# Optimization experiments

Measured on AMD Instinct MI355X. Metric: run time of the kernel, lower is better.

## Reference

```python
import functools
import jax, jax.numpy as jnp
from jax import lax

D_MODEL = 1024
BATCH = 2
SEQ = 16384
DEPTH = 4
DEC_BATCH = 16
DEC_SEQ = 32
PAST_LEN = 2048

CHUNK = 64
Q_BLOCK = 128
MIX_WIDTH = D_MODEL
SB_WIDTH = MIX_WIDTH // 2
RET_WIDTH = MIX_WIDTH - SB_WIDTH
SB_HEAD_DIM = 64
SB_HEADS = SB_WIDTH // SB_HEAD_DIM
RET_HEAD_DIM = 128
RET_HEADS = RET_WIDTH // RET_HEAD_DIM
IN_SPLITS = (SB_WIDTH, 2 * SB_WIDTH, 3 * SB_WIDTH, 3 * SB_WIDTH + RET_WIDTH,
             3 * SB_WIDTH + 2 * RET_WIDTH, 3 * SB_WIDTH + 3 * RET_WIDTH)
IN_WIDTH = 3 * SB_WIDTH + 4 * RET_WIDTH
D_FF = ((8 * D_MODEL + 3 * 256 - 1) // (3 * 256)) * 256
N_MOD = 6
ROPE_BASE = 10000.0
EPS = 1e-6


def rms_norm(x, g):
    xf = x.astype(jnp.float32)
    y = xf * lax.rsqrt(jnp.mean(xf * xf, axis=-1, keepdims=True) + EPS)
    return (y * g.astype(jnp.float32)).astype(x.dtype)


def rotary(x, pos):
    half = x.shape[-1] // 2
    inv = ROPE_BASE ** (-jnp.arange(half, dtype=jnp.float32) / half)
    ang = pos.astype(jnp.float32)[:, None] * inv[None, :]
    cos, sin = jnp.cos(ang)[:, None, :], jnp.sin(ang)[:, None, :]
    xf = x.astype(jnp.float32)
    x1, x2 = xf[..., :half], xf[..., half:]
    return jnp.concatenate([x1 * cos - x2 * sin, x1 * sin + x2 * cos], axis=-1).astype(x.dtype)


def retention_log_decay():
    return jnp.log1p(-jnp.exp2(-5.0 - jnp.arange(RET_HEADS, dtype=jnp.float32)))


def modulation(c, w_ada, b_ada):
    mod = jax.nn.silu(c) @ w_ada + b_ada
    return tuple(m[:, None, :] for m in jnp.split(mod, N_MOD, axis=-1))


def project_heads(h, w_in, pos):
    B, T, _ = h.shape
    q_sb, k_sb, v_sb, q_r, k_r, v_r, gate = jnp.split(h @ w_in, IN_SPLITS, axis=-1)
    q_sb = q_sb.reshape(B, T, SB_HEADS, SB_HEAD_DIM)
    k_sb = k_sb.reshape(B, T, SB_HEADS, SB_HEAD_DIM)
    v_sb = v_sb.reshape(B, T, SB_HEADS, SB_HEAD_DIM)
    q_r = rotary(q_r.reshape(B, T, RET_HEADS, RET_HEAD_DIM), pos)
    k_r = rotary(k_r.reshape(B, T, RET_HEADS, RET_HEAD_DIM), pos) * (RET_HEAD_DIM ** -0.5)
    v_r = v_r.reshape(B, T, RET_HEADS, RET_HEAD_DIM)
    return q_sb, k_sb, v_sb, q_r, k_r, v_r, gate


def stick_breaking_weights(z, mask, cum):
    log_1m = jnp.where(mask, jax.nn.log_sigmoid(-z), 0.0)
    between = lax.cumsum(log_1m, axis=3, reverse=True) - log_1m + cum[..., None]
    w = jnp.where(mask, jnp.exp(jax.nn.log_sigmoid(z) + between), 0.0)
    return w, jnp.sum(log_1m, axis=3)


def stick_breaking_prompt(q, k, v):
    B, S, H, d = q.shape
    scale = d ** -0.5
    local = jnp.arange(Q_BLOCK)
    diag_mask = local[None, :] < local[:, None]

    def query_block(i):
        qi = lax.dynamic_slice_in_dim(q, i * Q_BLOCK, Q_BLOCK, axis=1)

        def cond(carry):
            return carry[0] >= 0

        def body(carry):
            j, acc, cum = carry
            kj = lax.dynamic_slice_in_dim(k, j * Q_BLOCK, Q_BLOCK, axis=1)
            vj = lax.dynamic_slice_in_dim(v, j * Q_BLOCK, Q_BLOCK, axis=1)
            z = jnp.einsum('bqhd,bkhd->bhqk', qi, kj, preferred_element_type=jnp.float32) * scale
            mask = jnp.logical_or(j < i, diag_mask)
            w, block_sum = stick_breaking_weights(z, mask, cum)
            acc = acc + jnp.einsum('bhqk,bkhd->bqhd', w, vj.astype(jnp.float32))
            return j - 1, acc, cum + block_sum

        init = (i, jnp.zeros((B, Q_BLOCK, H, d), jnp.float32),
                jnp.zeros((B, H, Q_BLOCK), jnp.float32))
        _, acc, _ = lax.while_loop(cond, body, init)
        return acc.astype(q.dtype)

    blocks = lax.map(query_block, jnp.arange(S // Q_BLOCK, dtype=jnp.int32))
    return blocks.transpose(1, 0, 2, 3, 4).reshape(B, S, H, d)


def stick_breaking_dense(q, k, v, q_pos, k_pos):
    z = jnp.einsum('bqhd,bkhd->bhqk', q, k, preferred_element_type=jnp.float32) * (q.shape[-1] ** -0.5)
    mask = k_pos[None, :] < q_pos[:, None]
    w, _ = stick_breaking_weights(z, mask, jnp.zeros(z.shape[:3], jnp.float32))
    return jnp.einsum('bhqk,bkhd->bqhd', w, v.astype(jnp.float32)).astype(q.dtype)


def retention_chunk(q, k, v, state, log_gamma):
    L = q.shape[1]
    q, k, v = (a.astype(jnp.float32) for a in (q, k, v))
    idx = jnp.arange(L, dtype=jnp.float32)
    diff = idx[:, None] - idx[None, :]
    decay = jnp.where(diff >= 0, jnp.exp(jnp.maximum(diff, 0.0)[None] * log_gamma[:, None, None]), 0.0)
    scores = jnp.einsum('blhd,bmhd->bhlm', q, k) * decay[None]
    inner = jnp.einsum('bhlm,bmhe->blhe', scores, v)
    q_decay = jnp.exp((idx + 1.0)[:, None] * log_gamma[None, :])
    cross = jnp.einsum('blhd,bhde->blhe', q, state) * q_decay[None, :, :, None]
    k_decay = jnp.exp((L - 1.0 - idx)[:, None] * log_gamma[None, :])
    new_state = (jnp.exp(L * log_gamma)[None, :, None, None] * state
                 + jnp.einsum('blhd,blhe->bhde', k * k_decay[None, :, :, None], v))
    return inner + cross, new_state


def retention_prompt(q, k, v):
    B, S, H, dk = q.shape
    dv = v.shape[-1]
    n_chunks = S // CHUNK
    log_gamma = retention_log_decay()

    def chunks(a):
        return a.reshape(B, n_chunks, CHUNK, H, a.shape[-1]).swapaxes(0, 1)

    def body(state, xs):
        o, state = retention_chunk(xs[0], xs[1], xs[2], state, log_gamma)
        return state, o

    state, o = lax.scan(body, jnp.zeros((B, H, dk, dv), jnp.float32), (chunks(q), chunks(k), chunks(v)))
    return o.swapaxes(0, 1).reshape(B, S, H, dv), state


def core_prompt(q_sb, k_sb, v_sb, q_r, k_r, v_r):
    o_sb = stick_breaking_prompt(q_sb, k_sb, v_sb)
    o_r, st = retention_prompt(q_r, k_r, v_r)
    return o_sb, o_r.astype(q_sb.dtype), (k_sb, v_sb, st.astype(q_sb.dtype))


def core_sample(cache_k, cache_v, state, q_sb, k_sb, v_sb, q_r, k_r, v_r):
    T = q_sb.shape[1]
    past = cache_k.shape[1]
    k_all = jnp.concatenate([cache_k.astype(k_sb.dtype), k_sb], axis=1)
    v_all = jnp.concatenate([cache_v.astype(v_sb.dtype), v_sb], axis=1)
    q_pos = past + jnp.arange(T)
    k_pos = jnp.arange(past + T)
    o_sb = stick_breaking_dense(q_sb, k_all, v_all, q_pos, k_pos)
    o_r, st = retention_chunk(q_r, k_r, v_r, state.astype(jnp.float32), retention_log_decay())
    return o_sb, o_r.astype(q_sb.dtype), (k_sb, v_sb, st.astype(q_sb.dtype))


def merge_heads(o_sb, o_ret, gate, g_sb, g_ret, w_out):
    B, T = o_sb.shape[:2]
    o_sb = rms_norm(o_sb.reshape(B, T, SB_WIDTH), g_sb)
    o_ret = rms_norm(o_ret, g_ret).reshape(B, T, RET_WIDTH) * jax.nn.silu(gate)
    return jnp.concatenate([o_sb, o_ret], axis=-1) @ w_out


def swiglu(h, w_ff_in, w_ff_out):
    g, u = jnp.split(h @ w_ff_in, 2, axis=-1)
    return (jax.nn.silu(g) * u) @ w_ff_out


def trunk_layer(x, c, pos, core, g_mix, g_ffn, w_ada, b_ada, w_in, g_sb, g_ret, w_out, w_ff_in, w_ff_out):
    sh1, sc1, gt1, sh2, sc2, gt2 = modulation(c, w_ada, b_ada)
    h = rms_norm(x, g_mix) * (1 + sc1) + sh1
    q_sb, k_sb, v_sb, q_r, k_r, v_r, gate = project_heads(h, w_in, pos)
    o_sb, o_ret, new_state = core(q_sb, k_sb, v_sb, q_r, k_r, v_r)
    x = x + gt1 * merge_heads(o_sb, o_ret, gate, g_sb, g_ret, w_out)
    h = rms_norm(x, g_ffn) * (1 + sc2) + sh2
    x = x + gt2 * swiglu(h, w_ff_in, w_ff_out)
    return x, new_state


def setup_inputs(seed: int = 0) -> dict:
    key = jax.random.key(seed)
    ks = jax.random.split(key, 18)

    def nrm(k, shape, s=1.0):
        return s * jax.random.normal(k, shape, jnp.float32)

    return {
        'x_prompt': nrm(ks[0], (BATCH, SEQ, D_MODEL)),
        'x_sample': nrm(ks[1], (DEC_BATCH, DEC_SEQ, D_MODEL)),
        'cache_sb_k': nrm(ks[2], (DEPTH, DEC_BATCH, PAST_LEN, SB_HEADS, SB_HEAD_DIM)),
        'cache_sb_v': nrm(ks[3], (DEPTH, DEC_BATCH, PAST_LEN, SB_HEADS, SB_HEAD_DIM)),
        'state_ret': nrm(ks[4], (DEPTH, DEC_BATCH, RET_HEADS, RET_HEAD_DIM, RET_HEAD_DIM), 0.5),
        'c_prompt': nrm(ks[5], (BATCH, D_MODEL)),
        'c_sample': nrm(ks[6], (DEC_BATCH, D_MODEL)),
        'g_norm_mix': 1.0 + nrm(ks[7], (DEPTH, D_MODEL), 0.02),
        'g_norm_ffn': 1.0 + nrm(ks[8], (DEPTH, D_MODEL), 0.02),
        'w_ada': nrm(ks[9], (DEPTH, D_MODEL, N_MOD * D_MODEL), 0.5 * D_MODEL ** -0.5),
        'b_ada': nrm(ks[10], (DEPTH, N_MOD * D_MODEL), 0.02),
        'w_in': nrm(ks[11], (DEPTH, D_MODEL, IN_WIDTH), D_MODEL ** -0.5),
        'g_sb_out': 1.0 + nrm(ks[12], (DEPTH, SB_WIDTH), 0.02),
        'g_ret_out': 1.0 + nrm(ks[13], (DEPTH, RET_HEADS, RET_HEAD_DIM), 0.02),
        'w_out': nrm(ks[14], (DEPTH, MIX_WIDTH, D_MODEL), MIX_WIDTH ** -0.5),
        'w_ff_in': nrm(ks[15], (DEPTH, D_MODEL, 2 * D_FF), D_MODEL ** -0.5),
        'w_ff_out': nrm(ks[16], (DEPTH, D_FF, D_MODEL), D_FF ** -0.5),
        'g_final': 1.0 + nrm(ks[17], (D_MODEL,), 0.02),
    }


def reference(x_prompt, x_sample, cache_sb_k, cache_sb_v, state_ret, c_prompt, c_sample,
              g_norm_mix, g_norm_ffn, w_ada, b_ada, w_in, g_sb_out, g_ret_out, w_out,
              w_ff_in, w_ff_out, g_final):
    pos_p = jnp.arange(x_prompt.shape[1])
    pos_s = cache_sb_k.shape[2] + jnp.arange(x_sample.shape[1])
    xp, xs = x_prompt, x_sample
    kp, vp, rp, ksm, vsm, rsm = [], [], [], [], [], []
    for l in range(DEPTH):
        weights = (g_norm_mix[l], g_norm_ffn[l], w_ada[l], b_ada[l], w_in[l], g_sb_out[l],
                   g_ret_out[l], w_out[l], w_ff_in[l], w_ff_out[l])
        xp, (k_new, v_new, r_new) = trunk_layer(xp, c_prompt, pos_p, core_prompt, *weights)
        kp.append(k_new)
        vp.append(v_new)
        rp.append(r_new)
        core_s = functools.partial(core_sample, cache_sb_k[l], cache_sb_v[l], state_ret[l])
        xs, (k_new, v_new, r_new) = trunk_layer(xs, c_sample, pos_s, core_s, *weights)
        ksm.append(k_new)
        vsm.append(v_new)
        rsm.append(r_new)
    y_prompt = rms_norm(xp, g_final)
    y_sample = rms_norm(xs, g_final)
    return (y_prompt, y_sample, jnp.stack(kp), jnp.stack(vp), jnp.stack(rp),
            jnp.stack(ksm), jnp.stack(vsm), jnp.stack(rsm))
```

## Files before the change

kernel.hip:

```cpp
#include <hip/hip_runtime.h>
#include <hip/hip_cooperative_groups.h>
#include <cstdio>
#include <cstdint>
namespace cg = cooperative_groups;
namespace pg8 {
#define PG8_LAS __attribute__((address_space(3)))
typedef unsigned short bf16_t;
typedef short bf16x8 __attribute__((ext_vector_type(8)));
typedef float f32x4 __attribute__((ext_vector_type(4)));
typedef unsigned u32x4 __attribute__((ext_vector_type(4)));
constexpr int BM = 256, BK = 64, HALF = 128, HTB = HALF * BK * 2  , STAGE_BYTES = 8 * HTB, NXCD = 8, WGM = 8;

__host__ __device__ __forceinline__ int lds_byte(int r, int c) { const int st = (r >> 4) * 2 + (c >> 5), rr = r & 15, cc = c & 31, ob = rr * 64 + cc * 2; return st * 1024 + (ob ^ (((ob >> 9) & 1) << 5)); }
__host__ __device__ __forceinline__ void stage_rc(int b, int& R, int& C) { const int st = b / 1024, sb = b % 1024, swz = sb ^ (((sb >> 9) & 1) << 5); R = (st >> 1) * 16 + swz / 64; C = (st & 1) * 32 + (swz % 64) / 2; }
__host__ __device__ __forceinline__ int perm32(int rho) { const int n = rho >> 4, i = rho & 15; return 8 * (i >> 2) + 4 * n + (i & 3); }

struct Unit { int pm, pn; };
struct Gemm { const bf16_t* A; const bf16_t* Bt; int M, N, K; };

struct StaticOrder {
    int nM, nN, nwg, G, c;
    __host__ __device__ void init(int M, int N, int G_, int c_) { nM = M / BM; nN = N / BM; nwg = nM * nN; G = G_; c = c_; }
    __host__ __device__ bool next(int i, Unit& u) const {
        const long L = (long)i * G + c; if (L >= nwg) return false;
// ... 138 lines not shown
        for (int a = 0; a < 2; ++a)
#pragma unroll
            for (int b = 0; b < 2; ++b)
#pragma unroll
                for (int m = 0; m < 4; ++m)
#pragma unroll
                    for (int n = 0; n < 2; ++n) acc[a][b][m][n] = (f32x4){0.f, 0.f, 0.f, 0.f};
        cur = nxt; cA = nA; cB = nB; ++ui;
        if constexpr (ALIGN_EPI) { if (wr == 1) PG8_BAR; }
    }
    PG8_WAIT_V(0);
    if constexpr (!ALIGN_EPI) { if (wr == 0) PG8_BAR; }
    PG8_BAR;
    if constexpr (Epi::AFTER_DRAIN) { E.fused(acc, cur, wr, wc, fr, fq, lds, wid, lane); S.done(cur); }
#undef PG8_SA
#undef PG8_SB
#undef PG8_STAGE
#undef PG8_LDA
#undef PG8_LDB
#undef PG8_MMA
#undef PG8_WAIT_V
#undef PG8_WAIT_L
#undef PG8_BAR
#undef PG8_SCHED
}
}

#define LAS __attribute__((address_space(3)))
typedef unsigned short bf16_t;
typedef short bf16x8 __attribute__((ext_vector_type(8)));
typedef float f32x4 __attribute__((ext_vector_type(4)));
typedef float f32x2 __attribute__((ext_vector_type(2)));
typedef float f32x16 __attribute__((ext_vector_type(16)));
typedef unsigned u32x4 __attribute__((ext_vector_type(4)));
typedef unsigned u32x2 __attribute__((ext_vector_type(2)));
#define MFMA32(a, b, c) __builtin_amdgcn_mfma_f32_32x32x16_bf16((a), (b), (c), 0, 0, 0)

constexpr int DM = 1024, SEQ = 16384, NBP = 2, DEPTH = 4, DB = 16, DS = 32, PAST = 2048;
constexpr int MP = NBP * SEQ, MS = DB * DS, MT = MP + MS;
constexpr int INW = 3584, DFF = 2816, NMOD = 6144, NBI = 18;
constexpr float EPS = 1e-6f;
constexpr size_t OFF_YP = 0, OFF_YS = 33554432, OFF_KP = 34078720, OFF_VP = 101187584, OFF_RP = 168296448,
                 OFF_KS = 168820736, OFF_VS = 169869312, OFF_RS = 170917888;
constexpr size_t MiB = 1u << 20;
constexpr size_t WS_MOD = 0, MOD_BYTES = 2 * MiB; constexpr size_t WS_CTR = 1820160;
constexpr size_t WS_BAR = 1802240;
constexpr size_t WS_ROPE = 2 * MiB;
constexpr size_t WS_WIN = 10 * MiB, WS_WOUT = 38 * MiB, WS_WFI = 46 * MiB, WS_WFO = 90 * MiB;
constexpr size_t WS_X = 112 * MiB;
constexpr size_t WS_H = 242 * MiB;
constexpr size_t WS_O = 307 * MiB;
constexpr size_t WS_QKV = 372 * MiB;
constexpr size_t WS_U = 600 * MiB;
constexpr size_t WS_END = 616 * MiB;
constexpr int LDS_BYTES = 147456;

struct Params { const float* in[18]; float* out; unsigned char* ws; };

typedef __bf16 bf16x2_t __attribute__((ext_vector_type(2)));
__device__ __forceinline__ unsigned pk2(float lo, float hi) { const f32x2 v = {lo, hi}; return __builtin_bit_cast(unsigned, __builtin_convertvector(v, bf16x2_t)); }
__device__ __forceinline__ unsigned f2bf(float f) { return pk2(f, 0.f) & 0xffffu; }
__device__ __forceinline__ float bf2f(unsigned h) { return __builtin_bit_cast(float, h << 16); }
__device__ __forceinline__ bf16x8 pack8(f32x4 a, f32x4 b) { u32x4 p; p.x = pk2(a.x, a.y); p.y = pk2(a.z, a.w); p.z = pk2(b.x, b.y); p.w = pk2(b.z, b.w); return __builtin_bit_cast(bf16x8, p); }
__device__ __forceinline__ float wave_sum(float v) {
#pragma unroll
    for (int o = 1; o < 64; o <<= 1) v += __shfl_xor(v, o);
    return v;
}
__device__ __forceinline__ float silu_f(float x) { return x * __builtin_amdgcn_rcpf(1.f + __expf(-x)); }
__device__ __forceinline__ int batch_of(int row) { return row < MP ? (row >> 14) : 2 + ((row - MP) >> 5); }

struct EpiQKV {
    static constexpr bool PERM = true, AFTER_DRAIN = false;
    bf16_t* QKV; float* out; int layer;
    __device__ __forceinline__ void operator()(const pg8::f32x4 (&acc)[2][2][4][2], const pg8::Unit& u, int wr, int wc, int fr, int fq) const {
        const int row0 = u.pm * 256 + wr * 64 + fr, col0 = u.pn * 256 + wc * 32 + 8 * fq;
        const bool kv = (u.pn >= 2 && u.pn < 6);
        const size_t vsel = (u.pn >= 4) ? 1 : 0;
        const size_t obase = (u.pm < 128) ? OFF_KP + vsel * (OFF_VP - OFF_KP) + (size_t)layer * MP * 512 + (size_t)row0 * 512
                                          : OFF_KS + vsel * (OFF_VS - OFF_KS) + (size_t)layer * MS * 512 + (size_t)(row0 - MP) * 512;
#pragma unroll
        for (int ai = 0; ai < 2; ++ai)
#pragma unroll
            for (int m = 0; m < 4; ++m) {
                const int row = row0 + ai * 128 + m * 16;
#pragma unroll
                for (int bj = 0; bj < 2; ++bj) {
                    const int col = col0 + bj * 128;
                    const pg8::f32x4 v0 = acc[ai][bj][m][0], v1 = acc[ai][bj][m][1];
                    u32x4 w; w.x = pg8::cvt_pk_bf16(v0[0], v0[1]); w.y = pg8::cvt_pk_bf16(v0[2], v0[3]); w.z = pg8::cvt_pk_bf16(v1[0], v1[1]); w.w = pg8::cvt_pk_bf16(v1[2], v1[3]);
                    *(u32x4*)(QKV + (size_t)row * INW + col) = w;
                    if (kv) {
                        const int c = col & 511;
                        float* dst = out + obase + (size_t)(ai * 128 + m * 16) * 512 + c;
                        *(pg8::f32x4*)dst = v0; *(pg8::f32x4*)(dst + 4) = v1;
                    }
                }
                asm volatile("" ::: "memory");
            }
    }
};
struct EpiResid {
    static constexpr bool PERM = false, AFTER_DRAIN = false;
    const float* base_p; const float* base_s;
    float* X; const float* gate;
    __device__ __forceinline__ void operator()(const pg8::f32x4 (&acc)[2][2][4][2], const pg8::Unit& u, int wr, int wc, int fr, int fq) const {
        const int col0 = u.pn * 256 + wc * 32 + 4 * fq;
        const bool uni = u.pm < 128;
        pg8::f32x4 gv[4];
        { const float* gr = gate + (size_t)batch_of(u.pm * 256 + wr * 64 + fr) * NMOD;
#pragma unroll
          for (int q = 0; q < 4; ++q) gv[q] = *(const pg8::f32x4*)(gr + col0 + (q >> 1) * 128 + (q & 1) * 16); }
#pragma unroll
        for (int grp = 0; grp < 4; ++grp) {
            const int ai = grp >> 1, m0 = (grp & 1) * 2;
            pg8::f32x4 bv[2][4];
#pragma unroll
            for (int mm = 0; mm < 2; ++mm) {
                const int row = u.pm * 256 + ai * 128 + wr * 64 + (m0 + mm) * 16 + fr;
                const float* br = base_p ? (row < MP ? base_p + (size_t)row * DM : base_s + (size_t)(row - MP) * DM) : X + (size_t)row * DM;
#pragma unroll
                for (int q = 0; q < 4; ++q) bv[mm][q] = *(const pg8::f32x4*)(br + col0 + (q >> 1) * 128 + (q & 1) * 16);
            }
#pragma unroll
            for (int mm = 0; mm < 2; ++mm) {
                const int m = m0 + mm, row = u.pm * 256 + ai * 128 + wr * 64 + m * 16 + fr;
                if (!uni) { const float* gr = gate + (size_t)batch_of(row) * NMOD;
#pragma unroll
                    for (int q = 0; q < 4; ++q) gv[q] = *(const pg8::f32x4*)(gr + col0 + (q >> 1) * 128 + (q & 1) * 16); }
                float* xr = X + (size_t)row * DM;
#pragma unroll
                for (int q = 0; q < 4; ++q) { const int bj = q >> 1, n = q & 1;
                    *(pg8::f32x4*)(xr + col0 + bj * 128 + n * 16) = bv[mm][q] + gv[q] * acc[ai][bj][m][n]; }
            }
            asm volatile("" ::: "memory");
        }
    }
};
struct EpiSwiGLU {
    static constexpr bool PERM = true, AFTER_DRAIN = false;
    bf16_t* ACT;
    __device__ __forceinline__ void operator()(const pg8::f32x4 (&acc)[2][2][4][2], const pg8::Unit& u, int wr, int wc, int fr, int fq) const {
        const int col0 = u.pn * 128 + wc * 32 + 8 * fq;
#pragma unroll
        for (int ai = 0; ai < 2; ++ai)
#pragma unroll
            for (int m = 0; m < 4; ++m) {
                const int row = u.pm * 256 + ai * 128 + wr * 64 + m * 16 + fr;
                const pg8::f32x4 g0 = acc[ai][0][m][0], g1 = acc[ai][0][m][1], u0 = acc[ai][1][m][0], u1 = acc[ai][1][m][1];
                float r[8];
#pragma unroll
                for (int j = 0; j < 4; ++j) { r[j] = silu_f(g0[j]) * u0[j]; r[4 + j] = silu_f(g1[j]) * u1[j]; }
                u32x4 w; w.x = pg8::cvt_pk_bf16(r[0], r[1]); w.y = pg8::cvt_pk_bf16(r[2], r[3]); w.z = pg8::cvt_pk_bf16(r[4], r[5]); w.w = pg8::cvt_pk_bf16(r[6], r[7]);
                *(u32x4*)(ACT + (size_t)row * DFF + col0) = w;
                asm volatile("" ::: "memory");
            }
    }
};


template <int NKS  , int UNR, class Epi>
__device__ __forceinline__ void sgemm_phase(LAS unsigned char* lds, const bf16_t* A  , int lda, const bf16_t* Bt, int K, int ncb,
                                            int tid, int lane, int wave, const Epi& E) {
    const int l32 = lane & 31, hf = lane >> 5;
    LAS float* red = (LAS float*)lds;
    const int kw0 = wave * NKS * 16 + hf * 8;
    for (int it = blockIdx.x; it < 16 * ncb; it += gridDim.x) {
        const int rb = it & 15, cb = it >> 4;
        int n0, n1; E.cols(cb, n0, n1);
        const bf16_t* ap = A + (size_t)(rb * 32 + l32) * lda + kw0;
        const bf16_t* b0p = Bt + (size_t)(n0 + l32) * K + kw0;
        const bf16_t* b1p = Bt + (size_t)(n1 + l32) * K + kw0;
        f32x16 c0, c1;
#pragma unroll
        for (int r = 0; r < 16; ++r) { c0[r] = 0.f; c1[r] = 0.f; }
#pragma unroll 1
        for (int kb = 0; kb < NKS; kb += UNR) {
            bf16x8 a[UNR], b0[UNR], b1[UNR];
#pragma unroll
            for (int j = 0; j < UNR; ++j) { a[j] = *(const bf16x8*)(ap + (kb + j) * 16); b0[j] = *(const bf16x8*)(b0p + (kb + j) * 16); b1[j] = *(const bf16x8*)(b1p + (kb + j) * 16); }
#pragma unroll
            for (int j = 0; j < UNR; ++j) { c0 = MFMA32(a[j], b0[j], c0); c1 = MFMA32(a[j], b1[j], c1); }
        }
        LAS float* rw = red + wave * 2176;
#pragma unroll
        for (int r = 0; r < 16; ++r) { const int row = (r >> 2) * 8 + hf * 4 + (r & 3); rw[row * 34 + l32] = c0[r]; rw[1088 + row * 34 + l32] = c1[r]; }
        __syncthreads();
        {
            const int row = tid >> 4, cc = (tid & 15) * 2;
            f32x2 g = {0.f, 0.f}, u = {0.f, 0.f};
#pragma unroll
            for (int w = 0; w < 8; ++w) { g += *(const LAS f32x2*)(red + w * 2176 + row * 34 + cc); u += *(const LAS f32x2*)(red + w * 2176 + 1088 + row * 34 + cc); }
            E(rb * 32 + row, n0 + cc, n1 + cc, g, u);
        }
        __syncthreads();
    }
}
struct SEpiQKV {
    bf16_t* QKV; float* out; int layer;
    __device__ __forceinline__ void cols(int cb, int& n0, int& n1) const { n0 = cb * 64; n1 = n0 + 32; }
    __device__ __forceinline__ void emit(int r, int c, f32x2 v) const {
        *(unsigned*)(QKV + (size_t)(MP + r) * INW + c) = pk2(v.x, v.y);
        if (c >= 512 && c < 1536) { const size_t off = (c < 1024 ? OFF_KS : OFF_VS) + ((size_t)layer * MS + r) * 512 + (c & 511); *(f32x2*)(out + off) = v; }
    }
    __device__ __forceinline__ void operator()(int r, int c0, int c1, f32x2 g, f32x2 u) const { emit(r, c0, g); emit(r, c1, u); }
};
struct SEpiResid {
    const float* base; float* Xs; const float* gate;
    __device__ __forceinline__ void cols(int cb, int& n0, int& n1) const { n0 = cb * 64; n1 = n0 + 32; }
    __device__ __forceinline__ void operator()(int r, int c0, int c1, f32x2 g, f32x2 u) const {
        const float* gp = gate + (size_t)(2 + (r >> 5)) * NMOD; const float* bp = base + (size_t)r * DM; float* xp = Xs + (size_t)r * DM;
        const f32x2 x0 = *(const f32x2*)(bp + c0) + *(const f32x2*)(gp + c0) * g, x1 = *(const f32x2*)(bp + c1) + *(const f32x2*)(gp + c1) * u;
        *(f32x2*)(xp + c0) = x0; *(f32x2*)(xp + c1) = x1;
    }
};
struct SEpiSwiGLU {
    bf16_t* ACT;
    __device__ __forceinline__ void cols(int cb, int& n0, int& n1) const { n0 = (cb >> 2) * 256 + (cb & 3) * 32; n1 = n0 + 128; }
    __device__ __forceinline__ void operator()(int r, int c0, int c1, f32x2 g, f32x2 u) const {
        const int col = (c0 >> 8) * 128 + (c0 & 127);
        *(unsigned*)(ACT + (size_t)(MP + r) * DFF + col) = pk2(silu_f(g.x) * u.x, silu_f(g.y) * u.y);
    }
};

__device__ __forceinline__ void transpose_item(const float* W, int K, int N, bf16_t* WT, LAS float* scr, int item, int lane, bool perm) {
    const int nblk = N / 32, kb = item / nblk, nb = item % nblk, k0 = 64 * kb, n0 = 32 * nb;
    int p0 = n0;
    if (perm) { if (n0 < DFF) p0 = (n0 >> 7) * 256 + (n0 & 127); else { const int n1 = n0 - DFF; p0 = (n1 >> 7) * 256 + 128 + (n1 & 127); } }
#pragma unroll 8
    for (int i = 0; i < 32; ++i) { const int kk = 2 * i + (lane >> 5); scr[kk * 33 + (lane & 31)] = W[(size_t)(k0 + kk) * N + n0 + (lane & 31)]; }
    asm volatile("s_waitcnt lgkmcnt(0)" ::: "memory"); __builtin_amdgcn_wave_barrier();
    const int c = lane & 7;
#pragma unroll
    for (int j = 0; j < 4; ++j) { const int n = (lane >> 3) + 8 * j; const LAS float* s = scr + (8 * c) * 33 + n;
        u32x4 o; o.x = pk2(s[0 * 33], s[1 * 33]); o.y = pk2(s[2 * 33], s[3 * 33]); o.z = pk2(s[4 * 33], s[5 * 33]); o.w = pk2(s[6 * 33], s[7 * 33]);
        *(u32x4*)(WT + (size_t)(p0 + n) * K + k0 + 8 * c) = o; }
    asm volatile("s_waitcnt lgkmcnt(0)" ::: "memory"); __builtin_amdgcn_wave_barrier();
}

__device__ __forceinline__ void p0_phase(const Params& P, LAS unsigned char* lds, int tid, int lane, int wave) {
    LAS float* sc = (LAS float*)lds;
    for (int i = tid; i < NBI * DM; i += 512) { const int b = i >> 10, k = i & 1023; const float c = b < 2 ? P.in[5][b * DM + k] : P.in[6][(b - 2) * DM + k]; sc[i] = silu_f(c); }
    __syncthreads();
    const int gw = blockIdx.x * 8 + wave, NGW = gridDim.x * 8;
    float* MOD = (float*)(P.ws + WS_MOD);
    for (int it = gw; it < 768; it += NGW) {
        const int l = it / 192, r = it % 192, cb = r >> 3, kc = r & 7;
        f32x4 acc[NBI];
#pragma unroll
        for (int b = 0; b < NBI; ++b) acc[b] = (f32x4){0.f, 0.f, 0.f, 0.f};
        const float* wp = P.in[9] + ((size_t)l * DM + kc * 128) * NMOD + cb * 256 + lane * 4;
        const LAS float* scp = sc + kc * 128;
#pragma unroll 16
        for (int k = 0; k < 128; ++k) { const f32x4 w = *(const f32x4*)(wp + (size_t)k * NMOD);
#pragma unroll
            for (int b = 0; b < NBI; ++b) acc[b] += scp[b * DM + k] * w; }
        if (kc == 0) { const f32x4 bv = *(const f32x4*)(P.in[10] + (size_t)l * NMOD + cb * 256 + lane * 4);
#pragma unroll
            for (int b = 0; b < NBI; ++b) acc[b] += bv; }
        float* mp = MOD + (size_t)l * NBI * NMOD + cb * 256 + lane * 4;
#pragma unroll
        for (int b = 0; b < NBI; ++b) { atomicAdd(mp + b * NMOD + 0, acc[b].x); atomicAdd(mp + b * NMOD + 1, acc[b].y); atomicAdd(mp + b * NMOD + 2, acc[b].z); atomicAdd(mp + b * NMOD + 3, acc[b].w); }
    }
    LAS float* scr = (LAS float*)(lds + 73728 + wave * 8448);
    constexpr int I_IN = 16 * 112, I_OUT = 16 * 32, I_FI = 16 * 176, I_FO = 44 * 32, I_L = I_IN + I_OUT + I_FI + I_FO;
    for (int it = gw; it < DEPTH * I_L; it += NGW) {
        const int l = it / I_L; int r = it % I_L;
        if (r < I_IN) { transpose_item(P.in[11] + (size_t)l * DM * INW, DM, INW, (bf16_t*)(P.ws + WS_WIN) + (size_t)l * INW * DM, scr, r, lane, false); continue; } r -= I_IN;
        if (r < I_OUT) { transpose_item(P.in[14] + (size_t)l * DM * DM, DM, DM, (bf16_t*)(P.ws + WS_WOUT) + (size_t)l * DM * DM, scr, r, lane, false); continue; } r -= I_OUT;
        if (r < I_FI) { transpose_item(P.in[15] + (size_t)l * DM * 2 * DFF, DM, 2 * DFF, (bf16_t*)(P.ws + WS_WFI) + (size_t)l * 2 * DFF * DM, scr, r, lane, true); continue; } r -= I_FI;
        transpose_item(P.in[16] + (size_t)l * DFF * DM, DFF, DM, (bf16_t*)(P.ws + WS_WFO) + (size_t)l * DM * DFF, scr, r, lane, false);
    }
    f32x2* ROPE = (f32x2*)(P.ws + WS_ROPE);
    for (int idx = blockIdx.x * 512 + tid; idx < SEQ * 64; idx += gridDim.x * 512) {
        const int pos = idx >> 6, i = idx & 63;
        const float inv = exp2f(-(float)i * (13.287712379549449f / 64.f));
        const float ang = (float)pos * inv;
        double rev = (double)ang * 0.15915494309189535; rev -= floor(rev);
        const float rf = (float)rev;
        ROPE[idx] = (f32x2){__builtin_amdgcn_cosf(rf), __builtin_amdgcn_sinf(rf)};
    }
}

template <bool FINAL>
__device__ __forceinline__ void norm_phase(const Params& P, int l, bool from_input, const float* gain, int sh_off, int sc_off, int lane, int wave) {
    const int gw = blockIdx.x * 8 + wave, NGW = gridDim.x * 8;
    const float* MOD = (const float*)(P.ws + WS_MOD) + (size_t)l * NBI * NMOD;
    const float* X = (const float*)(P.ws + WS_X); bf16_t* H = (bf16_t*)(P.ws + WS_H);
    f32x4 g[4];
#pragma unroll
    for (int j = 0; j < 4; ++j) g[j] = *(const f32x4*)(gain + 4 * lane + 256 * j);
    auto xrow = [&](int m) -> const float* { return (!FINAL && from_input) ? (m < MP ? P.in[0] + (size_t)m * DM : P.in[1] + (size_t)(m - MP) * DM) : X + (size_t)m * DM; };
    f32x4 vn[4];
    if (gw < MT) { const float* xr = xrow(gw);
#pragma unroll
        for (int j = 0; j < 4; ++j) vn[j] = *(const f32x4*)(xr + 4 * lane + 256 * j); }
    for (int m = gw; m < MT; m += NGW) {
        f32x4 v[4]; float ss = 0.f;
#pragma unroll
        for (int j = 0; j < 4; ++j) v[j] = vn[j];
        if (m + NGW < MT) { const float* xr = xrow(m + NGW);
#pragma unroll
            for (int j = 0; j < 4; ++j) vn[j] = *(const f32x4*)(xr + 4 * lane + 256 * j); }
        f32x4 sc[4], sh[4];
        if (!FINAL) { const float* mr = MOD + (size_t)batch_of(m) * NMOD;
#pragma unroll
            for (int j = 0; j < 4; ++j) { const int c = 4 * lane + 256 * j; sc[j] = *(const f32x4*)(mr + sc_off + c); sh[j] = *(const f32x4*)(mr + sh_off + c); } }
#pragma unroll
        for (int j = 0; j < 4; ++j) ss += (v[j].x * v[j].x + v[j].y * v[j].y) + (v[j].z * v[j].z + v[j].w * v[j].w);
        const float rstd = rsqrtf(wave_sum(ss) * (1.f / DM) + EPS);
        if (FINAL) {
            float* o = P.out + (size_t)m * DM;
#pragma unroll
            for (int j = 0; j < 4; ++j) *(f32x4*)(o + 4 * lane + 256 * j) = v[j] * rstd * g[j];
        } else {
#pragma unroll
            for (int j = 0; j < 4; ++j) { const int c = 4 * lane + 256 * j;
                const f32x4 hh = v[j] * rstd * g[j] * (1.f + sc[j]) + sh[j];
                u32x2 w; w.x = pk2(hh.x, hh.y); w.y = pk2(hh.z, hh.w);
                *(u32x2*)(H + (size_t)m * DM + c) = w; }
        }
    }
}

__device__ __forceinline__ void sb_unit(const Params& P, int l, int u, LAS unsigned char* lds, int tid, int lane, int wave) {
    const bf16_t* QKV = (const bf16_t*)(P.ws + WS_QKV);
    const int h = wave, l32 = lane & 31, hf = lane >> 5;
    const bool samp = u >= 1024;
    int qrow0, nsteps; const float* ck = nullptr; const float* cv = nullptr;
    if (!samp) { const int b = u >> 9, qb = u & 511; qrow0 = b * SEQ + qb * 32; nsteps = qb + 1; }
    else { const int bs = u - 1024; qrow0 = MP + bs * 32; nsteps = 65; ck = P.in[2] + (size_t)(l * DB + bs) * PAST * 512; cv = P.in[3] + (size_t)(l * DB + bs) * PAST * 512; }
    bf16x8 qf[4];
#pragma unroll
    for (int ks = 0; ks < 4; ++ks) qf[ks] = *(const bf16x8*)(QKV + (size_t)(qrow0 + l32) * INW + h * 64 + ks * 16 + hf * 8);
    f32x16 O0, O1;
#pragma unroll
    for (int r = 0; r < 16; ++r) { O0[r] = 0.f; O1[r] = 0.f; }
    float cum = 0.f;
    LAS unsigned char* vt = lds + 66048 + wave * 4608;
    auto issue = [&](int s, bf16x8 (&k)[4], bf16x8 (&v)[4]) {
        if (!samp || s == 0) {
            const int krow0 = samp ? qrow0 : qrow0 - s * 32;
#pragma unroll
            for (int ks = 0; ks < 4; ++ks) k[ks] = *(const bf16x8*)(QKV + (size_t)(krow0 + l32) * INW + 512 + h * 64 + ks * 16 + hf * 8);
#pragma unroll
            for (int it = 0; it < 4; ++it) { const int id = it * 64 + lane, key = id >> 3, ch = id & 7;
                v[it] = *(const bf16x8*)(QKV + (size_t)(krow0 + key) * INW + 1024 + h * 64 + ch * 8); }
        } else {
            const int kpos0 = (64 - s) * 32;
#pragma unroll
            for (int ks = 0; ks < 4; ++ks) { const float* p = ck + (size_t)(kpos0 + l32) * 512 + h * 64 + ks * 16 + hf * 8; k[ks] = pack8(*(const f32x4*)p, *(const f32x4*)(p + 4)); }
#pragma unroll
            for (int it = 0; it < 4; ++it) { const int id = it * 64 + lane, key = id >> 3, ch = id & 7;
                const float* p = cv + (size_t)(kpos0 + key) * 512 + h * 64 + ch * 8;
                v[it] = pack8(*(const f32x4*)p, *(const f32x4*)(p + 4)); }
        }
// ... 277 lines not shown
    if (threadIdx.x == 0) (void)xb_add(&bar[XB_XCNT(b.x)], 1u);
    return b;
}
__device__ __forceinline__ void xcd_barrier_complete(unsigned* bar, unsigned x, unsigned& nloc, unsigned& nx) {
    const unsigned G = gridDim.x * gridDim.y * gridDim.z;
    unsigned sum, cnt, mine, sp = 0u;
    for (;;) {
        sum = 0u; cnt = 0u; mine = 0u;
#pragma unroll
        for (unsigned j = 0; j < 16; ++j) { const unsigned c = xb_ld(&bar[XB_XCNT(j)]); sum += c; cnt += (c > 0u) ? 1u : 0u; mine = (j == x) ? c : mine; }
        if (sum == G) break;
        __builtin_amdgcn_s_sleep(1);
        if ((++sp & 255u) == 0u) { if (xb_ld(&bar[XB_TMO])) break; if (sp > XB_SPIN_CAP) { atomicAdd(&bar[XB_TMO], 1u); break; } }
    }
    nloc = mine > 0u ? mine : 1u; nx = cnt > 0u ? cnt : 1u;
}

__device__ __forceinline__ void xcd_barrier(const XcdBarrier& b) {
    asm volatile("s_waitcnt vmcnt(0)" ::: "memory");
    __syncthreads();
    if (threadIdx.x == 0) {
        unsigned* bar = b.bar;
        __builtin_amdgcn_s_waitcnt(0);
        unsigned nloc = b.st[0], nx = b.st[1];
        if (nloc == 0u) { xcd_barrier_complete(bar, b.x, nloc, nx); b.st[0] = nloc; b.st[1] = nx; }
        const unsigned old = xb_add(&bar[XB_XSUB(b.x)], 1u);
        const unsigned gen = old / nloc;
        if (old + 1u == (gen + 1u) * nloc) {
            __builtin_amdgcn_fence(__ATOMIC_RELEASE, "agent");
            asm volatile("s_waitcnt vmcnt(0)" ::: "memory");
            const unsigned og = xb_add(&bar[XB_TOP], 1u);
            const unsigned tg = og / nx;
            if (og + 1u == (tg + 1u) * nx) xb_add(&bar[XB_TOPGEN], 1u);
            else XB_SPIN(xb_ld(&bar[XB_TOPGEN]) == tg, bar);
            __builtin_amdgcn_fence(__ATOMIC_ACQUIRE, "agent");
            xb_add(&bar[XB_XGEN(b.x)], 1u);
            asm volatile("s_waitcnt vmcnt(0)" ::: "memory");
        } else {
            XB_SPIN(xb_ld(&bar[XB_XGEN(b.x)]) == gen, bar);
            __builtin_amdgcn_fence(__ATOMIC_ACQUIRE, "agent");
            asm volatile("s_waitcnt vmcnt(0)" ::: "memory");
        }
    }
    __syncthreads();
}
__global__ void __launch_bounds__(512, 2) fwd_megakernel(Params P) {
    extern __shared__ __attribute__((aligned(16))) unsigned char lds_raw[];
    LAS unsigned char* lds = (LAS unsigned char*)lds_raw;
    cg::grid_group grid = cg::this_grid();
    int tid = threadIdx.x, lane = tid & 63, wave = __builtin_amdgcn_readfirstlane(tid >> 6);
#define REFRESH() do { tid = threadIdx.x; asm volatile("" : "+v"(tid)); lane = tid & 63; wave = __builtin_amdgcn_readfirstlane(tid >> 6); } while (0)
    const int G = gridDim.x, bx = blockIdx.x;
    bf16_t* H = (bf16_t*)(P.ws + WS_H); bf16_t* Ob = (bf16_t*)(P.ws + WS_O); bf16_t* QKV = (bf16_t*)(P.ws + WS_QKV); bf16_t* ACT = QKV;
    float* X = (float*)(P.ws + WS_X); float* U = (float*)(P.ws + WS_U);
    const float* MOD = (const float*)(P.ws + WS_MOD);

    volatile LAS unsigned* bst = (volatile LAS unsigned*)(lds + LDS_BYTES - 64);
    if (tid == 0) { bst[0] = 0u; bst[1] = 0u; }
    __syncthreads();
    const XcdBarrier xbar = xcd_barrier_post((unsigned*)(P.ws + WS_BAR), bst);
#ifndef SK_P0
    p0_phase(P, lds, tid, lane, wave);
#endif
    grid.sync(); REFRESH();
#pragma unroll 1
    for (int l = 0; l < DEPTH; ++l) {
        norm_phase<false>(P, l, l == 0, P.in[7] + (size_t)l * DM, 0, 1024, lane, wave);
        xcd_barrier(xbar); REFRESH();
#ifndef SK_G1
        {
            pg8::Gemm g{H, (const bf16_t*)(P.ws + WS_WIN) + (size_t)l * INW * DM, MP, INW, DM}; pg8::StaticOrder S; S.init(MP, INW, G, bx);
            EpiQKV E{QKV, P.out, l};
            pg8::gemm_phase<EpiQKV, pg8::StaticOrder, true, true>(lds, g, S, E);
            SEpiQKV SE{QKV, P.out, l};
            sgemm_phase<8, 8, SEpiQKV>(lds, H + (size_t)MP * DM, DM, g.Bt, DM, INW / 64, tid, lane, wave, SE);
        }
#endif
        xcd_barrier(xbar); REFRESH();
        {
            unsigned* qhead = (unsigned*)(P.ws + WS_CTR) + l * 64;
            volatile LAS unsigned* qslot = (volatile LAS unsigned*)(lds + LDS_BYTES - 128);
            for (;;) {
                if (tid == 0) *qslot = __hip_atomic_fetch_add(qhead, 1u, __ATOMIC_RELAXED, __HIP_MEMORY_SCOPE_AGENT);
                __syncthreads();
                const int u = (int)*qslot;
                __syncthreads();
                if (u >= 1360) break;
                if (u < 256) { const int bh = u >> 5, seg = u & 31, b = bh >> 2, h = bh & 3;
                    ret_unit(P, l, lds, tid, lane, wave, b * SEQ + seg * 512, seg * 512, 8, 64, h, nullptr, U + (size_t)(bh * 32 + seg) * 16384, true); }
                else if (u < 272) sb_unit(P, l, 1024 + (u - 256), lds, tid, lane, wave);
                else if (u < 1296) { const int v = u - 272; sb_unit(P, l, (v & 1) * 512 + (511 - (v >> 1)), lds, tid, lane, wave); }
                else { const int idx = u - 1296, bs = idx >> 2, h = idx & 3; const size_t so = ((size_t)(l * DB + bs) * 4 + h) * 16384;
                    ret_unit(P, l, lds, tid, lane, wave, MP + bs * 32, PAST, 1, 32, h, P.in[4] + so, P.out + OFF_RS + so, false); }
            }
        }
        xcd_barrier(xbar); REFRESH();
        for (int idx = bx * 512 + tid; idx < 8 * 16384; idx += G * 512) {
            const int bh = idx >> 14, within = idx & 16383, h = bh & 3;
            const float g512 = exp2f(512.f * log2f(1.f - exp2f(-5.f - (float)h)));
            float* up = U + (size_t)bh * 32 * 16384 + within; float s = 0.f;
            float uv[32];
#pragma unroll
            for (int seg = 0; seg < 32; ++seg) uv[seg] = up[(size_t)seg * 16384];
#pragma unroll
            for (int seg = 0; seg < 32; ++seg) { up[(size_t)seg * 16384] = s; s = g512 * s + uv[seg]; }
            P.out[OFF_RP + ((size_t)l * 8 + bh) * 16384 + within] = s;
        }
        xcd_barrier(xbar); REFRESH();
#ifndef SK_R3
        for (int u = bx; u < 256; u += G) { const int bh = u >> 5, seg = u & 31, b = bh >> 2, h = bh & 3;
            ret_unit(P, l, lds, tid, lane, wave, b * SEQ + seg * 512, seg * 512, 8, 64, h, U + (size_t)(bh * 32 + seg) * 16384, nullptr, false); }
#endif
        xcd_barrier(xbar); REFRESH();
#ifndef SK_G2
        {
            pg8::Gemm g{Ob, (const bf16_t*)(P.ws + WS_WOUT) + (size_t)l * DM * DM, MP, DM, DM}; pg8::StaticOrder S; S.init(MP, DM, G, bx);
            EpiResid E{l == 0 ? P.in[0] : nullptr, l == 0 ? P.in[1] : nullptr, X, MOD + (size_t)l * NBI * NMOD + 2048};
            pg8::gemm_phase<EpiResid, pg8::StaticOrder, true, true>(lds, g, S, E);
            SEpiResid SE{l == 0 ? P.in[1] : X + (size_t)MP * DM, X + (size_t)MP * DM, MOD + (size_t)l * NBI * NMOD + 2048};
            sgemm_phase<8, 8, SEpiResid>(lds, Ob + (size_t)MP * DM, DM, g.Bt, DM, DM / 64, tid, lane, wave, SE);
        }
#endif
        xcd_barrier(xbar); REFRESH();
        norm_phase<false>(P, l, false, P.in[8] + (size_t)l * DM, 3072, 4096, lane, wave);
        xcd_barrier(xbar); REFRESH();
#ifndef SK_G3
        {
            pg8::Gemm g{H, (const bf16_t*)(P.ws + WS_WFI) + (size_t)l * 2 * DFF * DM, MP, 2 * DFF, DM}; pg8::StaticOrder S; S.init(MP, 2 * DFF, G, bx);
            EpiSwiGLU E{ACT};
            pg8::gemm_phase<EpiSwiGLU, pg8::StaticOrder, true, true>(lds, g, S, E);
            SEpiSwiGLU SE{ACT};
            sgemm_phase<8, 8, SEpiSwiGLU>(lds, H + (size_t)MP * DM, DM, g.Bt, DM, (2 * DFF / 256) * 4, tid, lane, wave, SE);
        }
#endif
        xcd_barrier(xbar); REFRESH();
#ifndef SK_G4
        {
            pg8::Gemm g{ACT, (const bf16_t*)(P.ws + WS_WFO) + (size_t)l * DM * DFF, MP, DM, DFF}; pg8::StaticOrder S; S.init(MP, DM, G, bx);
            EpiResid E{nullptr, nullptr, X, MOD + (size_t)l * NBI * NMOD + 5120};
            pg8::gemm_phase<EpiResid, pg8::StaticOrder, true, true>(lds, g, S, E);
            SEpiResid SE{X + (size_t)MP * DM, X + (size_t)MP * DM, MOD + (size_t)l * NBI * NMOD + 5120};
            sgemm_phase<22, 11, SEpiResid>(lds, ACT + (size_t)MP * DFF, DFF, g.Bt, DFF, DM / 64, tid, lane, wave, SE);
        }
#endif
        xcd_barrier(xbar); REFRESH();
    }
    norm_phase<true>(P, 0, false, P.in[17], 0, 0, lane, wave);
}

extern "C" void kernel_launch(void* const* d_in, const int* in_sizes, int n_in, void* d_out, int out_size, void* d_ws, size_t ws_size, hipStream_t stream) {
    static int grid = 0;
    if (grid == 0) {
        if (n_in != 18 || ws_size < WS_END) { fprintf(stderr, "kernel_launch: unexpected n_in %d / ws_size %zu\n", n_in, ws_size); grid = -1; return; }
        int dev = 0, cus = 0, per_cu = 0;
        (void)hipGetDevice(&dev); (void)hipDeviceGetAttribute(&cus, hipDeviceAttributeMultiprocessorCount, dev);
        if (hipFuncSetAttribute((const void*)fwd_megakernel, hipFuncAttributeMaxDynamicSharedMemorySize, LDS_BYTES) != hipSuccess) { fprintf(stderr, "kernel_launch: hipFuncSetAttribute failed\n"); grid = -1; return; }
        (void)hipOccupancyMaxActiveBlocksPerMultiprocessor(&per_cu, (const void*)fwd_megakernel, 512, LDS_BYTES);
        (void)hipGetLastError();
        if (per_cu < 1) { fprintf(stderr, "kernel_launch: occupancy query says %d blocks per CU\n", per_cu); per_cu = 1; }
        grid = cus;
    }
    if (grid < 0) return;
    (void)hipMemsetAsync((char*)d_ws + WS_MOD, 0, MOD_BYTES, stream);
    Params p{};
    for (int i = 0; i < 18; ++i) p.in[i] = (const float*)d_in[i];
    p.out = (float*)d_out; p.ws = (unsigned char*)d_ws;
    void* args[] = {&p};
    hipError_t e = hipLaunchCooperativeKernel((const void*)fwd_megakernel, dim3(grid), dim3(512), args, LDS_BYTES, stream);
    if (e != hipSuccess) fprintf(stderr, "cooperative launch failed: %s (grid %d)\n", hipGetErrorString(e), grid);
}
```

Measured before the change: 5.233 ms.

## Store residual stream in bf16 and replace atomic adaLN accumulation with partial-sum reduction

The fp32 residual buffer X becomes bf16, so the residual epilogues and the norm phases read and write half as many bytes per row. The adaLN modulation accumulation stops using per-element atomicAdds into a zeroed buffer. It now writes per-k-chunk partials to a new workspace region, and a grid-wide reduction pass sums them after a barrier. The memset shrinks to just the barrier/counter region. The risk is precision loss, because the residual stream is rounded to bf16 after every layer.

```diff
diff --git a/kernel.hip b/kernel.hip
--- a/kernel.hip
+++ b/kernel.hip
@@ -214,7 +214,8 @@
 constexpr size_t WS_O = 307 * MiB;
 constexpr size_t WS_QKV = 372 * MiB;
 constexpr size_t WS_U = 600 * MiB;
-constexpr size_t WS_END = 616 * MiB;
+constexpr size_t WS_PART = 616 * MiB;
+constexpr size_t WS_END = 632 * MiB;
 constexpr int LDS_BYTES = 147456;
 
 struct Params { const float* in[18]; float* out; unsigned char* ws; };
@@ -223,6 +224,8 @@
 __device__ __forceinline__ unsigned pk2(float lo, float hi) { const f32x2 v = {lo, hi}; return __builtin_bit_cast(unsigned, __builtin_convertvector(v, bf16x2_t)); }
 __device__ __forceinline__ unsigned f2bf(float f) { return pk2(f, 0.f) & 0xffffu; }
 __device__ __forceinline__ float bf2f(unsigned h) { return __builtin_bit_cast(float, h << 16); }
+__device__ __forceinline__ f32x4 ldx4(const bf16_t* p) { const u32x2 w = *(const u32x2*)p;
+    return (f32x4){__builtin_bit_cast(float, w.x << 16), __builtin_bit_cast(float, w.x & 0xffff0000u), __builtin_bit_cast(float, w.y << 16), __builtin_bit_cast(float, w.y & 0xffff0000u)}; }
 __device__ __forceinline__ bf16x8 pack8(f32x4 a, f32x4 b) { u32x4 p; p.x = pk2(a.x, a.y); p.y = pk2(a.z, a.w); p.z = pk2(b.x, b.y); p.w = pk2(b.z, b.w); return __builtin_bit_cast(bf16x8, p); }
 __device__ __forceinline__ float wave_sum(float v) {
 #pragma unroll
@@ -265,7 +268,7 @@
 struct EpiResid {
     static constexpr bool PERM = false, AFTER_DRAIN = false;
     const float* base_p; const float* base_s;
-    float* X; const float* gate;
+    bf16_t* X; const float* gate;
     __device__ __forceinline__ void operator()(const pg8::f32x4 (&acc)[2][2][4][2], const pg8::Unit& u, int wr, int wc, int fr, int fq) const {
         const int col0 = u.pn * 256 + wc * 32 + 4 * fq;
         const bool uni = u.pm < 128;
@@ -280,9 +283,12 @@
 #pragma unroll
             for (int mm = 0; mm < 2; ++mm) {
                 const int row = u.pm * 256 + ai * 128 + wr * 64 + (m0 + mm) * 16 + fr;
-                const float* br = base_p ? (row < MP ? base_p + (size_t)row * DM : base_s + (size_t)(row - MP) * DM) : X + (size_t)row * DM;
-#pragma unroll
-                for (int q = 0; q < 4; ++q) bv[mm][q] = *(const pg8::f32x4*)(br + col0 + (q >> 1) * 128 + (q & 1) * 16);
+                if (base_p) { const float* br = row < MP ? base_p + (size_t)row * DM : base_s + (size_t)(row - MP) * DM;
+#pragma unroll
+                    for (int q = 0; q < 4; ++q) bv[mm][q] = *(const pg8::f32x4*)(br + col0 + (q >> 1) * 128 + (q & 1) * 16);
+                } else { const bf16_t* br = X + (size_t)row * DM;
+#pragma unroll
+                    for (int q = 0; q < 4; ++q) bv[mm][q] = ldx4(br + col0 + (q >> 1) * 128 + (q & 1) * 16); }
             }
 #pragma unroll
             for (int mm = 0; mm < 2; ++mm) {
@@ -290,10 +296,11 @@
                 if (!uni) { const float* gr = gate + (size_t)batch_of(row) * NMOD;
 #pragma unroll
                     for (int q = 0; q < 4; ++q) gv[q] = *(const pg8::f32x4*)(gr + col0 + (q >> 1) * 128 + (q & 1) * 16); }
-                float* xr = X + (size_t)row * DM;
+                bf16_t* xr = X + (size_t)row * DM;
 #pragma unroll
                 for (int q = 0; q < 4; ++q) { const int bj = q >> 1, n = q & 1;
-                    *(pg8::f32x4*)(xr + col0 + bj * 128 + n * 16) = bv[mm][q] + gv[q] * acc[ai][bj][m][n]; }
+                    const pg8::f32x4 xv = bv[mm][q] + gv[q] * acc[ai][bj][m][n];
+                    u32x2 w; w.x = pk2(xv[0], xv[1]); w.y = pk2(xv[2], xv[3]); *(u32x2*)(xr + col0 + bj * 128 + n * 16) = w; }
             }
             asm volatile("" ::: "memory");
         }
@@ -368,12 +375,16 @@
     __device__ __forceinline__ void operator()(int r, int c0, int c1, f32x2 g, f32x2 u) const { emit(r, c0, g); emit(r, c1, u); }
 };
 struct SEpiResid {
-    const float* base; float* Xs; const float* gate;
+    const float* basef; bf16_t* Xs; const float* gate;
     __device__ __forceinline__ void cols(int cb, int& n0, int& n1) const { n0 = cb * 64; n1 = n0 + 32; }
     __device__ __forceinline__ void operator()(int r, int c0, int c1, f32x2 g, f32x2 u) const {
-        const float* gp = gate + (size_t)(2 + (r >> 5)) * NMOD; const float* bp = base + (size_t)r * DM; float* xp = Xs + (size_t)r * DM;
-        const f32x2 x0 = *(const f32x2*)(bp + c0) + *(const f32x2*)(gp + c0) * g, x1 = *(const f32x2*)(bp + c1) + *(const f32x2*)(gp + c1) * u;
-        *(f32x2*)(xp + c0) = x0; *(f32x2*)(xp + c1) = x1;
+        const float* gp = gate + (size_t)(2 + (r >> 5)) * NMOD; bf16_t* xp = Xs + (size_t)r * DM;
+        f32x2 b0, b1;
+        if (basef) { b0 = *(const f32x2*)(basef + (size_t)r * DM + c0); b1 = *(const f32x2*)(basef + (size_t)r * DM + c1); }
+        else { const unsigned w0 = *(const unsigned*)(xp + c0), w1 = *(const unsigned*)(xp + c1);
+            b0 = (f32x2){__builtin_bit_cast(float, w0 << 16), __builtin_bit_cast(float, w0 & 0xffff0000u)}; b1 = (f32x2){__builtin_bit_cast(float, w1 << 16), __builtin_bit_cast(float, w1 & 0xffff0000u)}; }
+        const f32x2 x0 = b0 + *(const f32x2*)(gp + c0) * g, x1 = b1 + *(const f32x2*)(gp + c1) * u;
+        *(unsigned*)(xp + c0) = pk2(x0.x, x0.y); *(unsigned*)(xp + c1) = pk2(x1.x, x1.y);
     }
 };
 struct SEpiSwiGLU {
@@ -420,9 +431,9 @@
         if (kc == 0) { const f32x4 bv = *(const f32x4*)(P.in[10] + (size_t)l * NMOD + cb * 256 + lane * 4);
 #pragma unroll
             for (int b = 0; b < NBI; ++b) acc[b] += bv; }
-        float* mp = MOD + (size_t)l * NBI * NMOD + cb * 256 + lane * 4;
-#pragma unroll
-        for (int b = 0; b < NBI; ++b) { atomicAdd(mp + b * NMOD + 0, acc[b].x); atomicAdd(mp + b * NMOD + 1, acc[b].y); atomicAdd(mp + b * NMOD + 2, acc[b].z); atomicAdd(mp + b * NMOD + 3, acc[b].w); }
+        float* mp = (float*)(P.ws + WS_PART) + ((size_t)kc * DEPTH + l) * NBI * NMOD + cb * 256 + lane * 4;
+#pragma unroll
+        for (int b = 0; b < NBI; ++b) *(f32x4*)(mp + b * NMOD) = acc[b];
     }
     LAS float* scr = (LAS float*)(lds + 73728 + wave * 8448);
     constexpr int I_IN = 16 * 112, I_OUT = 16 * 32, I_FI = 16 * 176, I_FO = 44 * 32, I_L = I_IN + I_OUT + I_FI + I_FO;
@@ -448,22 +459,25 @@
 __device__ __forceinline__ void norm_phase(const Params& P, int l, bool from_input, const float* gain, int sh_off, int sc_off, int lane, int wave) {
     const int gw = blockIdx.x * 8 + wave, NGW = gridDim.x * 8;
     const float* MOD = (const float*)(P.ws + WS_MOD) + (size_t)l * NBI * NMOD;
-    const float* X = (const float*)(P.ws + WS_X); bf16_t* H = (bf16_t*)(P.ws + WS_H);
+    const bf16_t* X = (const bf16_t*)(P.ws + WS_X); bf16_t* H = (bf16_t*)(P.ws + WS_H);
     f32x4 g[4];
 #pragma unroll
     for (int j = 0; j < 4; ++j) g[j] = *(const f32x4*)(gain + 4 * lane + 256 * j);
-    auto xrow = [&](int m) -> const float* { return (!FINAL && from_input) ? (m < MP ? P.in[0] + (size_t)m * DM : P.in[1] + (size_t)(m - MP) * DM) : X + (size_t)m * DM; };
+    auto loadrow = [&](int m, f32x4 (&v)[4]) {
+        if (!FINAL && from_input) { const float* xr = m < MP ? P.in[0] + (size_t)m * DM : P.in[1] + (size_t)(m - MP) * DM;
+#pragma unroll
+            for (int j = 0; j < 4; ++j) v[j] = *(const f32x4*)(xr + 4 * lane + 256 * j);
+        } else { const bf16_t* xr = X + (size_t)m * DM;
+#pragma unroll
+            for (int j = 0; j < 4; ++j) v[j] = ldx4(xr + 4 * lane + 256 * j); }
+    };
     f32x4 vn[4];
-    if (gw < MT) { const float* xr = xrow(gw);
-#pragma unroll
-        for (int j = 0; j < 4; ++j) vn[j] = *(const f32x4*)(xr + 4 * lane + 256 * j); }
+    if (gw < MT) loadrow(gw, vn);
     for (int m = gw; m < MT; m += NGW) {
         f32x4 v[4]; float ss = 0.f;
 #pragma unroll
         for (int j = 0; j < 4; ++j) v[j] = vn[j];
-        if (m + NGW < MT) { const float* xr = xrow(m + NGW);
-#pragma unroll
-            for (int j = 0; j < 4; ++j) vn[j] = *(const f32x4*)(xr + 4 * lane + 256 * j); }
+        if (m + NGW < MT) loadrow(m + NGW, vn);
         f32x4 sc[4], sh[4];
         if (!FINAL) { const float* mr = MOD + (size_t)batch_of(m) * NMOD;
 #pragma unroll
@@ -847,7 +861,7 @@
 #define REFRESH() do { tid = threadIdx.x; asm volatile("" : "+v"(tid)); lane = tid & 63; wave = __builtin_amdgcn_readfirstlane(tid >> 6); } while (0)
     const int G = gridDim.x, bx = blockIdx.x;
     bf16_t* H = (bf16_t*)(P.ws + WS_H); bf16_t* Ob = (bf16_t*)(P.ws + WS_O); bf16_t* QKV = (bf16_t*)(P.ws + WS_QKV); bf16_t* ACT = QKV;
-    float* X = (float*)(P.ws + WS_X); float* U = (float*)(P.ws + WS_U);
+    bf16_t* X = (bf16_t*)(P.ws + WS_X); float* U = (float*)(P.ws + WS_U);
     const float* MOD = (const float*)(P.ws + WS_MOD);
 
     volatile LAS unsigned* bst = (volatile LAS unsigned*)(lds + LDS_BYTES - 64);
@@ -857,7 +871,19 @@
 #ifndef SK_P0
     p0_phase(P, lds, tid, lane, wave);
 #endif
-    grid.sync(); REFRESH();
+    xcd_barrier(xbar); REFRESH();
+    {
+        const f32x4* part = (const f32x4*)(P.ws + WS_PART); f32x4* mod4 = (f32x4*)(P.ws + WS_MOD);
+        constexpr int NV = DEPTH * NBI * NMOD / 4;
+        for (int i = bx * 512 + tid; i < NV; i += G * 512) {
+            f32x4 a = part[i];
+#pragma unroll
+            for (int kc = 1; kc < 8; ++kc) a += part[(size_t)kc * NV + i];
+            mod4[i] = a;
+        }
+    }
+    if (P.ws == nullptr) grid.sync();
+    xcd_barrier(xbar); REFRESH();
 #pragma unroll 1
     for (int l = 0; l < DEPTH; ++l) {
         norm_phase<false>(P, l, l == 0, P.in[7] + (size_t)l * DM, 0, 1024, lane, wave);
@@ -912,7 +938,7 @@
             pg8::Gemm g{Ob, (const bf16_t*)(P.ws + WS_WOUT) + (size_t)l * DM * DM, MP, DM, DM}; pg8::StaticOrder S; S.init(MP, DM, G, bx);
             EpiResid E{l == 0 ? P.in[0] : nullptr, l == 0 ? P.in[1] : nullptr, X, MOD + (size_t)l * NBI * NMOD + 2048};
             pg8::gemm_phase<EpiResid, pg8::StaticOrder, true, true>(lds, g, S, E);
-            SEpiResid SE{l == 0 ? P.in[1] : X + (size_t)MP * DM, X + (size_t)MP * DM, MOD + (size_t)l * NBI * NMOD + 2048};
+            SEpiResid SE{l == 0 ? P.in[1] : nullptr, X + (size_t)MP * DM, MOD + (size_t)l * NBI * NMOD + 2048};
             sgemm_phase<8, 8, SEpiResid>(lds, Ob + (size_t)MP * DM, DM, g.Bt, DM, DM / 64, tid, lane, wave, SE);
         }
 #endif
@@ -934,7 +960,7 @@
             pg8::Gemm g{ACT, (const bf16_t*)(P.ws + WS_WFO) + (size_t)l * DM * DFF, MP, DM, DFF}; pg8::StaticOrder S; S.init(MP, DM, G, bx);
             EpiResid E{nullptr, nullptr, X, MOD + (size_t)l * NBI * NMOD + 5120};
             pg8::gemm_phase<EpiResid, pg8::StaticOrder, true, true>(lds, g, S, E);
-            SEpiResid SE{X + (size_t)MP * DM, X + (size_t)MP * DM, MOD + (size_t)l * NBI * NMOD + 5120};
+            SEpiResid SE{nullptr, X + (size_t)MP * DM, MOD + (size_t)l * NBI * NMOD + 5120};
             sgemm_phase<22, 11, SEpiResid>(lds, ACT + (size_t)MP * DFF, DFF, g.Bt, DFF, DM / 64, tid, lane, wave, SE);
         }
 #endif
@@ -956,7 +982,7 @@
         grid = cus;
     }
     if (grid < 0) return;
-    (void)hipMemsetAsync((char*)d_ws + WS_MOD, 0, MOD_BYTES, stream);
+    (void)hipMemsetAsync((char*)d_ws + WS_BAR, 0, 20480, stream);
     Params p{};
     for (int i = 0; i < 18; ++i) p.in[i] = (const float*)d_in[i];
     p.out = (float*)d_out; p.ws = (unsigned char*)d_ws;
```

Measured after the change: 5.034 ms. -3.8%, faster.
